# Optimization experiments

Hardware: AMD Instinct MI355X
Metric: run time of the kernel (lower is better)

The kernel has to match this reference:

```python
import jax, jax.numpy as jnp
from jax import lax
import numpy as np

D_MODEL = 1024
BATCH = 4
SEQ = 8192
DEPTH = 1

EPS = 1e-6
D_FF = 2816
Q_BLOCK = 128
NEG = -1e30
FORCE_SCORE = 1e4
NSA_HEADS = 8
NSA_KV_GROUPS = 2
NSA_HPG = NSA_HEADS // NSA_KV_GROUPS
NSA_DK = 64
NSA_DV = 64
CMP_LEN = 32
CMP_STRIDE = 16
CMP_HID = 256
SEL_LEN = 64
SEL_TOPK = 16
WINDOW = 512
MLA_HEADS = 8
MLA_NOPE = 64
MLA_ROPE = 32
MLA_V = 64
MLA_Q_RANK = 256
MLA_KV_RANK = 128
ROPE_THETA = 10000.0
IN_SIZES = (NSA_HEADS * NSA_DK, 6 * NSA_KV_GROUPS * NSA_DK, 3 * NSA_HEADS, MLA_Q_RANK, MLA_KV_RANK, MLA_ROPE, 2 * D_MODEL)
D_IN = sum(IN_SIZES)


def rms_norm(x, g):
    xf = x.astype(jnp.float32)
    y = xf * lax.rsqrt(jnp.mean(xf * xf, axis=-1, keepdims=True) + EPS)
    return (y * g.astype(jnp.float32)).astype(x.dtype)


def swiglu(x, w_gate, w_up, w_down):
    return (jax.nn.silu(x @ w_gate) * (x @ w_up)) @ w_down


def masked_softmax(s, mask):
    s = jnp.where(mask, s, NEG)
    m = jnp.max(s, axis=-1, keepdims=True)
    e = jnp.exp(s - m) * mask
    return e / jnp.maximum(jnp.sum(e, axis=-1, keepdims=True), 1e-30)


def alibi_slopes(n):
    return (2.0 ** (-8.0 * np.arange(1, n + 1, dtype=np.float32) / n)).astype(np.float32)


def apply_rope(x, pos):
    half = x.shape[-1] // 2
    freqs = jnp.asarray(ROPE_THETA ** (-np.arange(half, dtype=np.float32) / half), jnp.float32)
    ang = pos.astype(jnp.float32)[:, None] * freqs[None, :]
    cos = jnp.cos(ang)[None, :, None, :]
    sin = jnp.sin(ang)[None, :, None, :]
    xf = x.astype(jnp.float32)
    x1, x2 = xf[..., :half], xf[..., half:]
    return jnp.concatenate([x1 * cos - x2 * sin, x1 * sin + x2 * cos], axis=-1).astype(x.dtype)


def nsa_compress(kv, pos_emb, w1, w2):
    b, s, g, d = kv.shape
    n_c = (s - CMP_LEN) // CMP_STRIDE + 1
    idx = np.arange(n_c)[:, None] * CMP_STRIDE + np.arange(CMP_LEN)[None, :]
    blocks = kv[:, idx] + pos_emb[None, None, :, None, :]
    blocks = blocks.transpose(0, 1, 3, 2, 4).reshape(b, n_c, g, CMP_LEN * d)
    return jax.nn.gelu(blocks @ w1) @ w2


def nsa_attention(q, k_cmp, v_cmp, k_slc, v_slc, k_win, v_win, branch_gates,
                  cmp_pos_k, cmp_w1_k, cmp_w2_k, cmp_pos_v, cmp_w1_v, cmp_w2_v):
    b, s, h, d = q.shape
    g, hg = NSA_KV_GROUPS, NSA_HPG
    n_c = (s - CMP_LEN) // CMP_STRIDE + 1
    n_sel = s // SEL_LEN
    top_k = min(SEL_TOPK, n_sel)
    n_tok = top_k * SEL_LEN
    kc = nsa_compress(k_cmp, cmp_pos_k, cmp_w1_k, cmp_w2_k)
    vc = nsa_compress(v_cmp, cmp_pos_v, cmp_w1_v, cmp_w2_v)
    cmp_end = jnp.asarray(np.arange(n_c) * CMP_STRIDE + CMP_LEN - 1, jnp.int32)
    c0 = np.arange(n_c) * CMP_STRIDE
    s0 = np.arange(n_sel) * SEL_LEN
    overlap = np.clip(np.minimum(c0[:, None] + CMP_LEN, s0[None, :] + SEL_LEN)
                      - np.maximum(c0[:, None], s0[None, :]), 0, None)
    overlap = jnp.asarray(overlap / CMP_LEN, jnp.float32)
    ks_blocks = k_slc.reshape(b, n_sel, SEL_LEN, g, d).transpose(0, 3, 1, 2, 4)
    vs_blocks = v_slc.reshape(b, n_sel, SEL_LEN, g, NSA_DV).transpose(0, 3, 1, 2, 4)
    kw = jnp.pad(k_win, ((0, 0), (WINDOW, 0), (0, 0), (0, 0)))
    vw = jnp.pad(v_win, ((0, 0), (WINDOW, 0), (0, 0), (0, 0)))
    qg = (q * NSA_DK ** -0.5).reshape(b, s, g, hg, d)
    gates = jax.nn.sigmoid(branch_gates.astype(jnp.float32)).reshape(b, s, g, hg, 3)
    slopes = jnp.asarray(alibi_slopes(h)).reshape(g, hg)[None, :, :, None, None]
    gather_blocks = jax.vmap(jax.vmap(lambda blk, ix: blk[ix]))
    sel_offsets = jnp.arange(SEL_LEN)
    blk_ids = jnp.arange(n_sel)
    win_offsets = jnp.arange(Q_BLOCK + WINDOW) - WINDOW

    def one_block(qi):
        q0 = qi * Q_BLOCK
        t = q0 + jnp.arange(Q_BLOCK)
        qb = lax.dynamic_slice_in_dim(qg, q0, Q_BLOCK, axis=1)
        gb = lax.dynamic_slice_in_dim(gates, q0, Q_BLOCK, axis=1)
        dist_c = t[:, None] - cmp_end[None, :]
        s_c = jnp.einsum('btghd,bigd->bghti', qb, kc).astype(jnp.float32) - slopes * dist_c.astype(jnp.float32)
        p_c = masked_softmax(s_c, dist_c >= 0)
        o_c = jnp.einsum('bghti,bigd->btghd', p_c.astype(vc.dtype), vc)
        imp = jnp.einsum('bghti,ij->bgtj', p_c, overlap)
        cur = (t // SEL_LEN)[:, None]
        forced = (blk_ids[None, :] == 0) | (blk_ids[None, :] == cur) | (blk_ids[None, :] == cur - 1)
        imp = jnp.where(blk_ids[None, :] <= cur, jnp.where(forced, FORCE_SCORE, imp), NEG)
        _, sel = lax.top_k(imp, top_k)
        ksel = gather_blocks(ks_blocks, sel).reshape(b, g, Q_BLOCK, n_tok, d)
        vsel = gather_blocks(vs_blocks, sel).reshape(b, g, Q_BLOCK, n_tok, NSA_DV)
        pos_s = (sel[..., None] * SEL_LEN + sel_offsets).reshape(b, g, Q_BLOCK, n_tok)
        dist_s = (t[None, None, :, None] - pos_s)[:, :, None]
        s_s = jnp.einsum('btghd,bgtnd->bghtn', qb, ksel).astype(jnp.float32) - slopes * dist_s.astype(jnp.float32)
        p_s = masked_softmax(s_s, dist_s >= 0)
        o_s = jnp.einsum('bghtn,bgtnd->btghd', p_s.astype(vsel.dtype), vsel)
        kwb = lax.dynamic_slice_in_dim(kw, q0, Q_BLOCK + WINDOW, axis=1)
        vwb = lax.dynamic_slice_in_dim(vw, q0, Q_BLOCK + WINDOW, axis=1)
        pos_w = q0 + win_offsets
        dist_w = t[:, None] - pos_w[None, :]
        mask_w = (dist_w >= 0) & (dist_w < WINDOW) & (pos_w[None, :] >= 0)
        s_w = jnp.einsum('btghd,bsgd->bghts', qb, kwb).astype(jnp.float32) - slopes * dist_w.astype(jnp.float32)
        p_w = masked_softmax(s_w, mask_w)
        o_w = jnp.einsum('bghts,bsgd->btghd', p_w.astype(vwb.dtype), vwb)
        o = gb[..., 0:1] * o_c + gb[..., 1:2] * o_s + gb[..., 2:3] * o_w
        return o.astype(q.dtype).reshape(b, Q_BLOCK, h * NSA_DV)

    out = lax.map(one_block, jnp.arange(s // Q_BLOCK))
    return out.transpose(1, 0, 2, 3).reshape(b, s, h * NSA_DV)


def mla_attention(c_q, c_kv, k_pe, q_norm_g, w_uq, kv_norm_g, w_ukv):
    b, s, _ = c_q.shape
    h = MLA_HEADS
    pos = jnp.arange(s)
    q = (rms_norm(c_q, q_norm_g) @ w_uq).reshape(b, s, h, MLA_NOPE + MLA_ROPE)
    kv = (rms_norm(c_kv, kv_norm_g) @ w_ukv).reshape(b, s, h, MLA_NOPE + MLA_V)
    q_pe = apply_rope(q[..., MLA_NOPE:], pos)
    k_rot = apply_rope(k_pe[:, :, None, :], pos)
    qf = jnp.concatenate([q[..., :MLA_NOPE], q_pe], axis=-1) * (MLA_NOPE + MLA_ROPE) ** -0.5
    k = jnp.concatenate([kv[..., :MLA_NOPE], jnp.broadcast_to(k_rot, (b, s, h, MLA_ROPE))], axis=-1)
    v = kv[..., MLA_NOPE:]

    def one_block(qi):
        q0 = qi * Q_BLOCK
        t = q0 + jnp.arange(Q_BLOCK)
        qb = lax.dynamic_slice_in_dim(qf, q0, Q_BLOCK, axis=1)
        sc = jnp.einsum('bthd,bshd->bhts', qb, k).astype(jnp.float32)
        sc = jnp.where(pos[None, :] <= t[:, None], sc, NEG)
        p = jax.nn.softmax(sc, axis=-1)
        o = jnp.einsum('bhts,bshd->bthd', p.astype(v.dtype), v)
        return o.reshape(b, Q_BLOCK, h * MLA_V)

    out = lax.map(one_block, jnp.arange(s // Q_BLOCK))
    return out.transpose(1, 0, 2, 3).reshape(b, s, h * MLA_V)


def setup_inputs(seed: int = 0) -> dict:
    key = jax.random.key(seed)
    ks = jax.random.split(key, 32)

    def dense(k, shape, fan_in):
        return jax.random.normal(k, shape, jnp.float32) * fan_in ** -0.5

    def gain(k, n):
        return 1.0 + 0.05 * jax.random.normal(k, (n,), jnp.float32)

    d_nsa = NSA_HEADS * NSA_DV
    d_mla = MLA_HEADS * MLA_V
    return {
        'x': jax.random.normal(ks[0], (BATCH, SEQ, D_MODEL), jnp.float32),
        'ff1_pre_g': gain(ks[1], D_MODEL),
        'ff1_post_g': gain(ks[2], D_MODEL),
        'ff1_w_gate': dense(ks[3], (D_MODEL, D_FF), D_MODEL),
        'ff1_w_up': dense(ks[4], (D_MODEL, D_FF), D_MODEL),
        'ff1_w_down': dense(ks[5], (D_FF, D_MODEL), D_FF),
        'mix_pre_g': gain(ks[6], D_MODEL),
        'mix_post_g': gain(ks[7], D_MODEL),
        'w_in': dense(ks[8], (D_MODEL, D_IN), D_MODEL),
        'cmp_pos_k': 0.1 * jax.random.normal(ks[9], (CMP_LEN, NSA_DK), jnp.float32),
        'cmp_w1_k': dense(ks[10], (CMP_LEN * NSA_DK, CMP_HID), CMP_LEN * NSA_DK),
        'cmp_w2_k': dense(ks[11], (CMP_HID, NSA_DK), CMP_HID),
        'cmp_pos_v': 0.1 * jax.random.normal(ks[12], (CMP_LEN, NSA_DV), jnp.float32),
        'cmp_w1_v': dense(ks[13], (CMP_LEN * NSA_DV, CMP_HID), CMP_LEN * NSA_DV),
        'cmp_w2_v': dense(ks[14], (CMP_HID, NSA_DV), CMP_HID),
        'mla_q_norm_g': gain(ks[15], MLA_Q_RANK),
        'mla_w_uq': dense(ks[16], (MLA_Q_RANK, MLA_HEADS * (MLA_NOPE + MLA_ROPE)), MLA_Q_RANK),
        'mla_kv_norm_g': gain(ks[17], MLA_KV_RANK),
        'mla_w_ukv': dense(ks[18], (MLA_KV_RANK, MLA_HEADS * (MLA_NOPE + MLA_V)), MLA_KV_RANK),
        'w_proj_nsa': dense(ks[19], (d_nsa, D_MODEL), d_nsa),
        'w_proj_mla': dense(ks[20], (d_mla, D_MODEL), d_mla),
        'w_out': dense(ks[21], (D_MODEL, D_MODEL), D_MODEL),
        'ff2_pre_g': gain(ks[22], D_MODEL),
        'ff2_post_g': gain(ks[23], D_MODEL),
        'ff2_w_gate': dense(ks[24], (D_MODEL, D_FF), D_MODEL),
        'ff2_w_up': dense(ks[25], (D_MODEL, D_FF), D_MODEL),
        'ff2_w_down': dense(ks[26], (D_FF, D_MODEL), D_FF),
    }


def reference(x, ff1_pre_g, ff1_post_g, ff1_w_gate, ff1_w_up, ff1_w_down, mix_pre_g, mix_post_g, w_in,
              cmp_pos_k, cmp_w1_k, cmp_w2_k, cmp_pos_v, cmp_w1_v, cmp_w2_v,
              mla_q_norm_g, mla_w_uq, mla_kv_norm_g, mla_w_ukv, w_proj_nsa, w_proj_mla, w_out,
              ff2_pre_g, ff2_post_g, ff2_w_gate, ff2_w_up, ff2_w_down):
    b, s, _ = x.shape
    split_at = [int(v) for v in np.cumsum(IN_SIZES)[:-1]]
    for _layer in range(DEPTH):
        x = x + 0.5 * rms_norm(swiglu(rms_norm(x, ff1_pre_g), ff1_w_gate, ff1_w_up, ff1_w_down), ff1_post_g)
        hmix = rms_norm(x, mix_pre_g)
        z = hmix @ w_in
        q_nsa, kv_nsa, g_nsa, c_q, c_kv, k_pe, g_merge = jnp.split(z, split_at, axis=-1)
        q_nsa = q_nsa.reshape(b, s, NSA_HEADS, NSA_DK)
        kv_nsa = kv_nsa.reshape(b, s, 6, NSA_KV_GROUPS, NSA_DK)
        g_nsa = g_nsa.reshape(b, s, NSA_HEADS, 3)
        y_nsa = nsa_attention(q_nsa, kv_nsa[:, :, 0], kv_nsa[:, :, 1], kv_nsa[:, :, 2], kv_nsa[:, :, 3],
                              kv_nsa[:, :, 4], kv_nsa[:, :, 5], g_nsa,
# ... rest of the reference not shown
```

## Files before the change

### kernel.hip

```cpp
#include <hip/hip_runtime.h>
#include <hip/hip_cooperative_groups.h>
#include <cstdio>
#include <cstdint>
namespace cg = cooperative_groups;
namespace pg8 {
#define PG8_LAS __attribute__((address_space(3)))
typedef unsigned short bf16_t;
typedef short bf16x8 __attribute__((ext_vector_type(8)));
typedef float f32x4 __attribute__((ext_vector_type(4)));
typedef unsigned u32x4 __attribute__((ext_vector_type(4)));
constexpr int BM = 256, BK = 64, HALF = 128, HTB = HALF * BK * 2  , STAGE_BYTES = 8 * HTB, NXCD = 8, WGM = 8;

__host__ __device__ __forceinline__ int lds_byte(int r, int c) { const int st = (r >> 4) * 2 + (c >> 5), rr = r & 15, cc = c & 31, ob = rr * 64 + cc * 2; return st * 1024 + (ob ^ (((ob >> 9) & 1) << 5)); }
__host__ __device__ __forceinline__ void stage_rc(int b, int& R, int& C) { const int st = b / 1024, sb = b % 1024, swz = sb ^ (((sb >> 9) & 1) << 5); R = (st >> 1) * 16 + swz / 64; C = (st & 1) * 32 + (swz % 64) / 2; }
__host__ __device__ __forceinline__ int perm32(int rho) { const int n = rho >> 4, i = rho & 15; return 8 * (i >> 2) + 4 * n + (i & 3); }

struct Unit { int pm, pn; };
struct Gemm { const bf16_t* A; const bf16_t* Bt; int M, N, K; };

struct StaticOrder {
    int nM, nN, nwg, G, c;
    __host__ __device__ void init(int M, int N, int G_, int c_) { nM = M / BM; nN = N / BM; nwg = nM * nN; G = G_; c = c_; }
    __host__ __device__ bool next(int i, Unit& u) const {
        const long L = (long)i * G + c; if (L >= nwg) return false;
// ... 282 lines not shown
        const int pn = u.pn;
#pragma unroll
        for (int ai = 0; ai < 2; ++ai)
#pragma unroll
            for (int m = 0; m < 4; ++m) { const size_t row = EPI_ROW(ai, m);
#pragma unroll
                for (int bj = 0; bj < 2; ++bj)
#pragma unroll
                    for (int n = 0; n < 2; ++n) { const int cin = EPI_CIN(bj, n); f32x4 v = acc[ai][bj][m][n];
                        if ((pn == 3 || pn == 4) && bj == 1) {
                            bf16* vt = (pn == 3) ? VTS : VTW; const int b = (int)(row >> 13), s = (int)(row & 8191), cv = cin - 128;
#pragma unroll
                            for (int e = 0; e < 4; ++e) vt[((size_t)(b * 128 + cv + e)) * SEQ + s] = f2bf(v[e]);
                        } else {
                            bf16* dst;
                            if (pn < 2) { dst = QN + row * 512 + pn * 256 + cin; v = v * 0.125f; }
                            else if (pn < 7) dst = Z1 + row * Z1P + (pn - 2) * 256 + cin;
                            else dst = GM + row * 2048 + (pn - 7) * 256 + cin;
                            u32x2 w; w.x = cvtpk(v[0], v[1]); w.y = cvtpk(v[2], v[3]); *(u32x2*)dst = w;
                        } } }
    }
};
struct EpiGelu { static constexpr bool PERM = false, AFTER_DRAIN = false; bf16* O; int ldc;
    __device__ __forceinline__ void operator()(const f32x4 (&acc)[2][2][4][2], const Unit& u, int wr, int wc, int fr, int fq) const {
#pragma unroll
        for (int ai = 0; ai < 2; ++ai)
#pragma unroll
            for (int m = 0; m < 4; ++m) { bf16* rp = O + EPI_ROW(ai, m) * ldc + u.pn * 256;
#pragma unroll
                for (int bj = 0; bj < 2; ++bj)
#pragma unroll
                    for (int n = 0; n < 2; ++n) { const f32x4 v = acc[ai][bj][m][n];
                        u32x2 w; w.x = cvtpk(gelu_tanh(v[0]), gelu_tanh(v[1])); w.y = cvtpk(gelu_tanh(v[2]), gelu_tanh(v[3])); *(u32x2*)(rp + EPI_CIN(bj, n)) = w; } }
    }
};
struct EpiQup { static constexpr bool PERM = false, AFTER_DRAIN = false; bf16* QM;
    __device__ __forceinline__ void operator()(const f32x4 (&acc)[2][2][4][2], const Unit& u, int wr, int wc, int fr, int fq) const {
        const float sc = 0.10206207261596575f;
#pragma unroll
        for (int ai = 0; ai < 2; ++ai)
#pragma unroll
            for (int m = 0; m < 4; ++m) { bf16* rp = QM + EPI_ROW(ai, m) * 768 + u.pn * 256;
#pragma unroll
                for (int bj = 0; bj < 2; ++bj)
#pragma unroll
                    for (int n = 0; n < 2; ++n) { const f32x4 v = acc[ai][bj][m][n] * sc;
                        u32x2 w; w.x = cvtpk(v[0], v[1]); w.y = cvtpk(v[2], v[3]); *(u32x2*)(rp + EPI_CIN(bj, n)) = w; } }
    }
};
struct EpiKVup { static constexpr bool PERM = false, AFTER_DRAIN = false; bf16* KM; bf16* VTM;
    __device__ __forceinline__ void operator()(const f32x4 (&acc)[2][2][4][2], const Unit& u, int wr, int wc, int fr, int fq) const {
        const int pn = u.pn;
#pragma unroll
// ... 17 lines not shown
#pragma unroll
            for (int m = 0; m < 4; ++m) { const size_t row = EPI_ROW(ai, m);
#pragma unroll
                for (int bj = 0; bj < 2; ++bj)
#pragma unroll
                    for (int n = 0; n < 2; ++n) { const int col = u.pn * 256 + EPI_CIN(bj, n); const f32x4 v = acc[ai][bj][m][n];
                        const u32x2 gw = *(const u32x2*)(GM + row * 2048 + (SECOND ? 1024 : 0) + col);
                        float o0 = sigmoidf(bflo(gw.x)) * v[0], o1 = sigmoidf(bfhi(gw.x)) * v[1], o2 = sigmoidf(bflo(gw.y)) * v[2], o3 = sigmoidf(bfhi(gw.y)) * v[3];
                        bf16* dst = MG + row * DM + col;
                        if (SECOND) { const u32x2 pw = *(const u32x2*)dst; o0 += bflo(pw.x); o1 += bfhi(pw.x); o2 += bflo(pw.y); o3 += bfhi(pw.y); }
                        u32x2 w; w.x = cvtpk(o0, o1); w.y = cvtpk(o2, o3); *(u32x2*)dst = w; } }
    }
};

__device__ __forceinline__ int crow(int r, int hi) { return (r & 3) + 8 * (r >> 2) + 4 * hi; }
template <int ND0> __device__ __forceinline__ f32x16 qk_sub(const LAS char* Kt, int pitch, int sub, const bf16x8* qr, int r32, int hi) {
    f32x16 acc;
#pragma unroll
    for (int r = 0; r < 16; ++r) acc[r] = 0.f;
    const LAS char* kb = Kt + (sub * 32 + r32) * pitch + hi * 16;
#pragma unroll
    for (int d0 = 0; d0 < ND0; ++d0) { const bf16x8 kf = *(const LAS bf16x8*)(kb + d0 * 32); acc = __builtin_amdgcn_mfma_f32_32x32x16_bf16(kf, qr[d0], acc, 0, 0, 0); }
    return acc;
}
__device__ __forceinline__ void pv_sub(f32x16& o0, f32x16& o1, const LAS char* Vt, int sub, const f32x16& p, int r32, int hi) {
#pragma unroll
    for (int j = 0; j < 2; ++j) {
        u32x4 pw; pw.x = cvtpk(p[8 * j + 0], p[8 * j + 1]); pw.y = cvtpk(p[8 * j + 2], p[8 * j + 3]); pw.z = cvtpk(p[8 * j + 4], p[8 * j + 5]); pw.w = cvtpk(p[8 * j + 6], p[8 * j + 7]);
        const bf16x8 pb = __builtin_bit_cast(bf16x8, pw);
#pragma unroll
        for (int dblk = 0; dblk < 2; ++dblk) {
            const LAS char* vp = Vt + (32 * dblk + r32) * 136 + (32 * sub + 16 * j + 4 * hi) * 2;
            const u32x2 lo = *(const LAS u32x2*)vp, h2 = *(const LAS u32x2*)(vp + 16);
            u32x4 vw; vw.x = lo.x; vw.y = lo.y; vw.z = h2.x; vw.w = h2.y;
            const bf16x8 vf = __builtin_bit_cast(bf16x8, vw);
            if (dblk == 0) o0 = __builtin_amdgcn_mfma_f32_32x32x16_bf16(vf, pb, o0, 0, 0, 0); else o1 = __builtin_amdgcn_mfma_f32_32x32x16_bf16(vf, pb, o1, 0, 0, 0);
        }
    }
}
__device__ __forceinline__ void softmax_step(f32x16& s0, f32x16& s1, float& m, float& l, f32x16& o0, f32x16& o1) {
    float mx = fmaxf(s0[0], s1[0]);
#pragma unroll
    for (int r = 1; r < 16; ++r) mx = fmaxf(mx, fmaxf(s0[r], s1[r]));
    mx = fmaxf(mx, __shfl_xor(mx, 32));
    const float mn = fmaxf(m, mx), alpha = __expf(m - mn); m = mn;
    float sum = 0.f;
#pragma unroll
    for (int r = 0; r < 16; ++r) { const float p0 = s0[r] > -1e29f ? __expf(s0[r] - mn) : 0.f; const float p1 = s1[r] > -1e29f ? __expf(s1[r] - mn) : 0.f; s0[r] = p0; s1[r] = p1; sum += p0 + p1; }
    l = l * alpha + sum;
#pragma unroll
    for (int r = 0; r < 16; ++r) { o0[r] *= alpha; o1[r] *= alpha; }
}
__device__ __forceinline__ void zero16(f32x16& a) {
#pragma unroll
    for (int r = 0; r < 16; ++r) a[r] = 0.f;
}

__device__ __forceinline__ void mla_unit(int b, int h, int qb, const bf16* QM, const bf16* KM, const bf16* KR, const bf16* VTM, bf16* YM, LAS char* lds, const int wid, const int lane) {
    const int tid = wid * 64 + lane, r32 = lane & 31, hi = lane >> 5;
    const int q0 = qb * 256 + wid * 32, t = q0 + r32;
    const size_t rowq = (size_t)b * SEQ + t;
    bf16x8 qr[6];
#pragma unroll
    for (int d0 = 0; d0 < 6; ++d0) qr[d0] = *(const bf16x8*)(QM + rowq * 768 + h * 96 + d0 * 16 + hi * 8);
    {
        u32x4 a = __builtin_bit_cast(u32x4, qr[4]), bb = __builtin_bit_cast(u32x4, qr[5]);
        float x1[8] = {bflo(a.x), bfhi(a.x), bflo(a.y), bfhi(a.y), bflo(a.z), bfhi(a.z), bflo(a.w), bfhi(a.w)};
        float x2[8] = {bflo(bb.x), bfhi(bb.x), bflo(bb.y), bfhi(bb.y), bflo(bb.z), bfhi(bb.z), bflo(bb.w), bfhi(bb.w)};
#pragma unroll
        for (int e = 0; e < 8; ++e) { float cs, sn; rope_cs(t, 8 * hi + e, cs, sn); const float y1 = x1[e] * cs - x2[e] * sn, y2 = x1[e] * sn + x2[e] * cs; x1[e] = y1; x2[e] = y2; }
        a.x = cvtpk(x1[0], x1[1]); a.y = cvtpk(x1[2], x1[3]); a.z = cvtpk(x1[4], x1[5]); a.w = cvtpk(x1[6], x1[7]);
        bb.x = cvtpk(x2[0], x2[1]); bb.y = cvtpk(x2[2], x2[3]); bb.z = cvtpk(x2[4], x2[5]); bb.w = cvtpk(x2[6], x2[7]);
        qr[4] = __builtin_bit_cast(bf16x8, a); qr[5] = __builtin_bit_cast(bf16x8, bb);
    }
    float m = NEGF, l = 0.f; f32x16 o0, o1; zero16(o0); zero16(o1);
    const int NT = (qb + 1) * 4;
    const bf16* ksrc = KM + ((size_t)b * SEQ + (tid >> 3)) * 512 + h * 64 + (tid & 7) * 8;
    const bf16* rsrc = KR + ((size_t)b * SEQ + ((tid & 255) >> 2)) * 32 + (tid & 3) * 8;
    const bf16* vsrc = VTM + ((size_t)(b * 8 + h) * 64 + (tid >> 3)) * SEQ + (tid & 7) * 8;
    const int kdst = (tid >> 3) * 208 + (tid & 7) * 16, rdst = ((tid & 255) >> 2) * 208 + 128 + (tid & 3) * 16, vdst = (tid >> 3) * 136 + (tid & 7) * 16;
    u32x4 sk, sr, sv;
#define MLA_LOAD(it) do { sk = *(const u32x4*)(ksrc + (size_t)(it) * 64 * 512); if (tid < 256) sr = *(const u32x4*)(rsrc + (size_t)(it) * 64 * 32); sv = *(const u32x4*)(vsrc + (it) * 64); } while (0)
#define MLA_STORE(buf) do { *(LAS u32x4*)(lds + L_KB + (buf) * KB_SZ + kdst) = sk; if (tid < 256) *(LAS u32x4*)(lds + L_KB + (buf) * KB_SZ + rdst) = sr; \
        LAS char* vp_ = lds + L_VB + (buf) * VB_SZ + vdst; u32x2 a_; a_.x = sv.x; a_.y = sv.y; *(LAS u32x2*)vp_ = a_; a_.x = sv.z; a_.y = sv.w; *(LAS u32x2*)(vp_ + 8) = a_; } while (0)
    sr = (u32x4){0u, 0u, 0u, 0u};
    MLA_LOAD(0); MLA_STORE(0); __syncthreads();
    for (int it = 0; it < NT; ++it) {
        const bool more = it + 1 < NT;
        if (more) MLA_LOAD(it + 1);
        const int kv0 = it * 64;
        if (kv0 <= q0 + 31) {
            const LAS char* Kb = lds + L_KB + (it & 1) * KB_SZ; const LAS char* Vb = lds + L_VB + (it & 1) * VB_SZ;
            f32x16 s0 = qk_sub<6>(Kb, 208, 0, qr, r32, hi), s1 = qk_sub<6>(Kb, 208, 1, qr, r32, hi);
            if (kv0 + 63 > q0) {
#pragma unroll
                for (int r = 0; r < 16; ++r) { const int kp = kv0 + crow(r, hi); if (kp > t) s0[r] = NEGF; if (kp + 32 > t) s1[r] = NEGF; }
            }
            softmax_step(s0, s1, m, l, o0, o1);
            pv_sub(o0, o1, Vb, 0, s0, r32, hi); pv_sub(o0, o1, Vb, 1, s1, r32, hi);
        }
        if (more) MLA_STORE((it + 1) & 1);
        __syncthreads();
    }
#undef MLA_LOAD
#undef MLA_STORE
    l += __shfl_xor(l, 32);
    const float inv = 1.f / l;
    bf16* orow = YM + rowq * 512 + h * 64 + 4 * hi;
#pragma unroll
    for (int a = 0; a < 4; ++a) {
        u32x2 w; w.x = cvtpk(o0[4 * a] * inv, o0[4 * a + 1] * inv); w.y = cvtpk(o0[4 * a + 2] * inv, o0[4 * a + 3] * inv); *(u32x2*)(orow + 8 * a) = w;
        w.x = cvtpk(o1[4 * a] * inv, o1[4 * a + 1] * inv); w.y = cvtpk(o1[4 * a + 2] * inv, o1[4 * a + 3] * inv); *(u32x2*)(orow + 32 + 8 * a) = w;
    }
}

__device__ __forceinline__ int next_set(unsigned long long u0, unsigned long long u1, int from) {
    if (from < 64) { const unsigned long long x = u0 >> from; if (x) return from + __builtin_ctzll(x); from = 64; }
    if (from < 128) { const unsigned long long x = u1 >> (from - 64); if (x) return from + __builtin_ctzll(x); }
    return 128;
}
__device__ __forceinline__ void nsa_unit(int b, int g, int tile, bf16* QN  , const bf16* Z1, const bf16* KC, const bf16* VCT, const bf16* VTS, const bf16* VTW, LAS char* lds, const int wid, const int lane) {
    const int tid = wid * 64 + lane, r32 = lane & 31, hi = lane >> 5;
    const int t0 = tile * 64, cur = tile, tl = r32 >> 2, hh = r32 & 3, head = 4 * g + hh, tok = 8 * wid + tl, t = t0 + tok, bg = b * 2 + g;
    const size_t rowq = (size_t)b * SEQ + t;
    bf16x8 qr[4];
#pragma unroll
    for (int d0 = 0; d0 < 4; ++d0) qr[d0] = *(const bf16x8*)(QN + rowq * 512 + head * 64 + d0 * 16 + hi * 8);
    const float slope = __builtin_amdgcn_exp2f(-(float)(head + 1));
    const bf16* gz = Z1 + rowq * Z1P + 1184 + head * 3;
    const float g0 = sigmoidf(bf2f(gz[0])), g1 = sigmoidf(bf2f(gz[1])), g2 = sigmoidf(bf2f(gz[2]));
    LAS float* imp = (LAS float*)(lds + L_IMP);
    LAS unsigned* selm = (LAS unsigned*)(lds + L_SELM);
    LAS unsigned* wun = (LAS unsigned*)(lds + L_WUN);
    for (int i = lane; i < 8 * IMP_P; i += 64) imp[8 * wid * IMP_P + i] = 0.f;
    f32x16 out0, out1; zero16(out0); zero16(out1);
    const int krow = tid >> 3, kch = tid & 7;
    const int kdst = krow * 144 + kch * 16, vdst = krow * 136 + kch * 16;
    u32x4 sk, sv;
#define NSA_STORE(buf, withv) do { *(LAS u32x4*)(lds + L_KB + (buf) * KB_SZ + kdst) = sk; if (withv) { LAS char* vp_ = lds + L_VB + (buf) * VB_SZ + vdst; u32x2 a_; a_.x = sv.x; a_.y = sv.y; *(LAS u32x2*)vp_ = a_; a_.x = sv.z; a_.y = sv.w; *(LAS u32x2*)(vp_ + 8) = a_; } } while (0)

    const int ncmp = t0 / 16 + 3, nct = (ncmp + 63) / 64;
    const bf16* kcsrc = KC + ((size_t)bg * 512 + krow) * 64 + kch * 8;
    const bf16* vcsrc = VCT + ((size_t)bg * 64 + krow) * 512 + kch * 8;
    float mc = NEGF, lc = 0.f;
    {
        sk = *(const u32x4*)kcsrc; NSA_STORE(0, false); __syncthreads();
        for (int it = 0; it < nct; ++it) {
            const bool more = it + 1 < nct;
            if (more) sk = *(const u32x4*)(kcsrc + (size_t)(it + 1) * 64 * 64);
            const LAS char* Kb = lds + L_KB + (it & 1) * KB_SZ;
            f32x16 s0 = qk_sub<4>(Kb, 144, 0, qr, r32, hi), s1 = qk_sub<4>(Kb, 144, 1, qr, r32, hi);
            float mx = NEGF;
#pragma unroll
            for (int r = 0; r < 16; ++r) { const int i0 = it * 64 + crow(r, hi); const int d0_ = t - (16 * i0 + 31), d1_ = d0_ - 512;
                s0[r] = d0_ >= 0 ? s0[r] - slope * (float)d0_ : NEGF; s1[r] = d1_ >= 0 ? s1[r] - slope * (float)d1_ : NEGF; mx = fmaxf(mx, fmaxf(s0[r], s1[r])); }
            mx = fmaxf(mx, __shfl_xor(mx, 32));
            const float mn = fmaxf(mc, mx), alpha = __expf(mc - mn); mc = mn;
            float sum = 0.f;
#pragma unroll
            for (int r = 0; r < 16; ++r) { sum += (s0[r] > -1e29f ? __expf(s0[r] - mn) : 0.f) + (s1[r] > -1e29f ? __expf(s1[r] - mn) : 0.f); }
            lc = lc * alpha + sum;
            if (more) NSA_STORE((it + 1) & 1, false);
            __syncthreads();
        }
        lc += __shfl_xor(lc, 32);
    }
    {
        const float invl = 1.f / fmaxf(lc, 1e-30f);
        f32x16 o0, o1; zero16(o0); zero16(o1);
        sk = *(const u32x4*)kcsrc; sv = *(const u32x4*)vcsrc; NSA_STORE(0, true); __syncthreads();
        for (int it = 0; it < nct; ++it) {
            const bool more = it + 1 < nct;
            if (more) { sk = *(const u32x4*)(kcsrc + (size_t)(it + 1) * 64 * 64); sv = *(const u32x4*)(vcsrc + (it + 1) * 64); }
            const LAS char* Kb = lds + L_KB + (it & 1) * KB_SZ; const LAS char* Vb = lds + L_VB + (it & 1) * VB_SZ;
            f32x16 s0 = qk_sub<4>(Kb, 144, 0, qr, r32, hi), s1 = qk_sub<4>(Kb, 144, 1, qr, r32, hi);
#pragma unroll
            for (int r = 0; r < 16; ++r) { const int i0 = it * 64 + crow(r, hi); const int d0_ = t - (16 * i0 + 31), d1_ = d0_ - 512;
                s0[r] = d0_ >= 0 ? __expf(s0[r] - slope * (float)d0_ - mc) * invl : 0.f; s1[r] = d1_ >= 0 ? __expf(s1[r] - slope * (float)d1_ - mc) * invl : 0.f; }
            pv_sub(o0, o1, Vb, 0, s0, r32, hi); pv_sub(o0, o1, Vb, 1, s1, r32, hi);
#pragma unroll
            for (int sub = 0; sub < 2; ++sub) {
                f32x16 ps = sub ? s1 : s0;
#pragma unroll
                for (int r = 0; r < 16; ++r) { ps[r] += __shfl_xor(ps[r], 1); ps[r] += __shfl_xor(ps[r], 2); }
                LAS float* row = imp + tok * IMP_P + (it * 64 + sub * 32) / 4 + hi;
                if (hh == 0) {
#pragma unroll
                    for (int a = 0; a < 4; ++a) row[2 * a] += (ps[4 * a] + ps[4 * a + 1]) + (ps[4 * a + 2] + 0.5f * ps[4 * a + 3]);
                }
                LDS_WAIT();
                if (hh == 0) {
#pragma unroll
                    for (int a = 0; a < 4; ++a) row[2 * a + 1] += 0.5f * ps[4 * a + 3];
                }
                LDS_WAIT();
            }
            if (more) NSA_STORE((it + 1) & 1, true);
            __syncthreads();
        }
#pragma unroll
        for (int r = 0; r < 16; ++r) { out0[r] += g0 * o0[r]; out1[r] += g0 * o1[r]; }
    }
    {
        const int nlast = cur - 2;
        for (int tk = 0; tk < 8; ++tk) {
            const LAS float* row = imp + (8 * wid + tk) * IMP_P;
            const int j0 = lane, j1 = lane + 64; const float v0 = row[j0], v1 = row[j1];
            int c0 = 0, c1 = 0;
            for (int jj = 1; jj <= nlast; ++jj) { const float x = row[jj]; c0 += (x > v0 || (x == v0 && jj < j0)) ? 1 : 0; c1 += (x > v1 || (x == v1 && jj < j1)) ? 1 : 0; }
            const bool s0 = j0 >= 1 && j0 <= nlast && c0 < 13, s1 = j1 <= nlast && c1 < 13;
            unsigned long long m0 = __ballot(s0), m1 = __ballot(s1);
            m0 |= 1ull;
            if (cur < 64) m0 |= 1ull << cur; else m1 |= 1ull << (cur - 64);
            if (cur >= 1) { if (cur - 1 < 64) m0 |= 1ull << (cur - 1); else m1 |= 1ull << (cur - 65); }
            if (lane == 0) { selm[(8 * wid + tk) * 4 + 0] = (unsigned)m0; selm[(8 * wid + tk) * 4 + 1] = (unsigned)(m0 >> 32); selm[(8 * wid + tk) * 4 + 2] = (unsigned)m1; selm[(8 * wid + tk) * 4 + 3] = (unsigned)(m1 >> 32); }
        }
        LDS_WAIT();
        if (lane < 4) { unsigned x = 0; for (int tk = 0; tk < 8; ++tk) x |= selm[(8 * wid + tk) * 4 + lane]; wun[wid * 4 + lane] = x; }
        __syncthreads();
    }
    const unsigned long long tm0 = (unsigned long long)selm[tok * 4 + 0] | ((unsigned long long)selm[tok * 4 + 1] << 32), tm1 = (unsigned long long)selm[tok * 4 + 2] | ((unsigned long long)selm[tok * 4 + 3] << 32);
    unsigned long long wu0, wu1, gu0 = 0, gu1 = 0;
    {
        const unsigned a0 = __builtin_amdgcn_readfirstlane(wun[wid * 4 + 0]), a1 = __builtin_amdgcn_readfirstlane(wun[wid * 4 + 1]), a2 = __builtin_amdgcn_readfirstlane(wun[wid * 4 + 2]), a3 = __builtin_amdgcn_readfirstlane(wun[wid * 4 + 3]);
        wu0 = (unsigned long long)a0 | ((unsigned long long)a1 << 32); wu1 = (unsigned long long)a2 | ((unsigned long long)a3 << 32);
        for (int w = 0; w < 8; ++w) {
            const unsigned b0 = __builtin_amdgcn_readfirstlane(wun[w * 4 + 0]), b1 = __builtin_amdgcn_readfirstlane(wun[w * 4 + 1]), b2 = __builtin_amdgcn_readfirstlane(wun[w * 4 + 2]), b3 = __builtin_amdgcn_readfirstlane(wun[w * 4 + 3]);
            gu0 |= (unsigned long long)b0 | ((unsigned long long)b1 << 32); gu1 |= (unsigned long long)b2 | ((unsigned long long)b3 << 32);
        }
    }
    {
        const bf16* ksrc = Z1 + ((size_t)b * SEQ + krow) * Z1P + 256 + g * 64 + kch * 8;
        const bf16* vsrc = VTS + ((size_t)(b * 128 + g * 64 + krow)) * SEQ + kch * 8;
        float m = NEGF, l = 0.f; f32x16 o0, o1; zero16(o0); zero16(o1);
        int j = next_set(gu0, gu1, 0);
        sk = *(const u32x4*)(ksrc + (size_t)j * 64 * Z1P); sv = *(const u32x4*)(vsrc + j * 64); NSA_STORE(0, true); __syncthreads();
        int par = 0;
        while (j < 128) {
            const int nj = next_set(gu0, gu1, j + 1);
            const bool more = nj < 128;
            if (more) { sk = *(const u32x4*)(ksrc + (size_t)nj * 64 * Z1P); sv = *(const u32x4*)(vsrc + nj * 64); }
            const bool wsel = ((j < 64 ? (wu0 >> j) : (wu1 >> (j - 64))) & 1ull) != 0;
            if (wsel) {
                const LAS char* Kb = lds + L_KB + par * KB_SZ; const LAS char* Vb = lds + L_VB + par * VB_SZ;
                f32x16 s0 = qk_sub<4>(Kb, 144, 0, qr, r32, hi), s1 = qk_sub<4>(Kb, 144, 1, qr, r32, hi);
                const bool tsel = ((j < 64 ? (tm0 >> j) : (tm1 >> (j - 64))) & 1ull) != 0;
#pragma unroll
                for (int r = 0; r < 16; ++r) { const int d0_ = t - (j * 64 + crow(r, hi)), d1_ = d0_ - 32;
                    s0[r] = (tsel && d0_ >= 0) ? s0[r] - slope * (float)d0_ : NEGF; s1[r] = (tsel && d1_ >= 0) ? s1[r] - slope * (float)d1_ : NEGF; }
                softmax_step(s0, s1, m, l, o0, o1);
                pv_sub(o0, o1, Vb, 0, s0, r32, hi); pv_sub(o0, o1, Vb, 1, s1, r32, hi);
            }
            if (more) NSA_STORE(par ^ 1, true);
            __syncthreads();
            par ^= 1; j = nj;
        }
        l += __shfl_xor(l, 32);
        const float sc = g1 / fmaxf(l, 1e-30f);
#pragma unroll
        for (int r = 0; r < 16; ++r) { out0[r] += sc * o0[r]; out1[r] += sc * o1[r]; }
    }
    {
        const bf16* ksrc = Z1 + ((size_t)b * SEQ + krow) * Z1P + 512 + g * 64 + kch * 8;
        const bf16* vsrc = VTW + ((size_t)(b * 128 + g * 64 + krow)) * SEQ + kch * 8;
        float m = NEGF, l = 0.f; f32x16 o0, o1; zero16(o0); zero16(o1);
        const int kt_first = (t0 >= 512) ? (t0 - 512) / 64 : 0, kt_last = t0 / 64;
        sk = *(const u32x4*)(ksrc + (size_t)kt_first * 64 * Z1P); sv = *(const u32x4*)(vsrc + kt_first * 64); NSA_STORE(0, true); __syncthreads();
        int par = 0;
        for (int kt = kt_first; kt <= kt_last; ++kt) {
            const bool more = kt < kt_last;
            if (more) { sk = *(const u32x4*)(ksrc + (size_t)(kt + 1) * 64 * Z1P); sv = *(const u32x4*)(vsrc + (kt + 1) * 64); }
            const LAS char* Kb = lds + L_KB + par * KB_SZ; const LAS char* Vb = lds + L_VB + par * VB_SZ;
            f32x16 s0 = qk_sub<4>(Kb, 144, 0, qr, r32, hi), s1 = qk_sub<4>(Kb, 144, 1, qr, r32, hi);
#pragma unroll
            for (int r = 0; r < 16; ++r) { const int d0_ = t - (kt * 64 + crow(r, hi)), d1_ = d0_ - 32;
                s0[r] = (d0_ >= 0 && d0_ < 512) ? s0[r] - slope * (float)d0_ : NEGF; s1[r] = (d1_ >= 0 && d1_ < 512) ? s1[r] - slope * (float)d1_ : NEGF; }
            softmax_step(s0, s1, m, l, o0, o1);
            pv_sub(o0, o1, Vb, 0, s0, r32, hi); pv_sub(o0, o1, Vb, 1, s1, r32, hi);
            if (more) NSA_STORE(par ^ 1, true);
            __syncthreads();
            par ^= 1;
        }
        l += __shfl_xor(l, 32);
        const float sc = g2 / fmaxf(l, 1e-30f);
#pragma unroll
        for (int r = 0; r < 16; ++r) { out0[r] += sc * o0[r]; out1[r] += sc * o1[r]; }
    }
#undef NSA_STORE
    bf16* orow = QN + rowq * 512 + head * 64 + 4 * hi;
#pragma unroll
    for (int a = 0; a < 4; ++a) {
        u32x2 w; w.x = cvtpk(out0[4 * a], out0[4 * a + 1]); w.y = cvtpk(out0[4 * a + 2], out0[4 * a + 3]); *(u32x2*)(orow + 8 * a) = w;
// ... 75 lines not shown
        transpose_mat(in[I_WPM], 1024, MapPlain{}, 512, 1024, WPM, scr, gw, NGW, lane);
        transpose_mat(in[I_WOUT], 1024, MapPlain{}, 1024, 1024, WOUT, scr, gw, NGW, lane);
        transpose_mat(in[I_WUQ], 768, MapPlain{}, 256, 768, WUQ, scr, gw, NGW, lane);
        transpose_mat(in[I_WUKV], 1024, MapUkv{}, 128, 1024, WUKV, scr, gw, NGW, lane);
        transpose_mat(in[I_CW1K], 256, MapPlain{}, 2048, 256, CW1K, scr, gw, NGW, lane);
        transpose_mat(in[I_CW1V], 256, MapPlain{}, 2048, 256, CW1V, scr, gw, NGW, lane);
        for (int m = gw; m < MTOK; m += NGW) { const f32x4* xr = (const f32x4*)(in[I_X] + (size_t)m * DM) + lane; f32x4 v[4];
#pragma unroll
            for (int j = 0; j < 4; ++j) v[j] = xr[64 * j];
            rms_row_to_bf16(v, in[I_F1PRE], A1 + (size_t)m * DM, lane); }
        __syncthreads();
    }
    SEAM(0);
    if (IN(1)) GEMM_CALL(EpiSwiglu, A1, WGU1, MTOK, 5632, 1024, c, (EpiSwiglu{H}));
    SEAM(1);
    if (IN(2)) GEMM_CALL(EpiF32, H, WD1, MTOK, 1024, 2816, c, (EpiF32{F, DM}));
    SEAM(2);
    if (IN(3)) { IDS(); rowop<true>(F, in[I_X], 0.5f, in[I_F1POST], X, in[I_MPRE], A1, gw, NGW, lane); }
    SEAM(3);
    if (IN(4)) GEMM_CALL(EpiWin, A1, WIN, MTOK, 3840, 1024, c, (EpiWin{QN, Z1, GM, VTS, VTW}));
    SEAM(4);
    if (IN(5)) {
        IDS();
        for (int ch = gt; ch < 2 * 4096 * 256; ch += NGT) {
            const int kv = ch >> 20, r = (ch >> 8) & 4095, c8 = ch & 255, l = c8 >> 3, d0 = (c8 & 7) * 8, bgi = r >> 9, i = r & 511, b = bgi >> 1, g = bgi & 1;
            u32x4 o = (u32x4){0u, 0u, 0u, 0u};
            if (i < 511) {
                const u32x4 z = *(const u32x4*)(Z1 + ((size_t)b * SEQ + 16 * i + l) * Z1P + kv * 128 + g * 64 + d0);
                const float* pe = (kv ? in[I_CPV] : in[I_CPK]) + l * 64 + d0; const f32x4 p0 = *(const f32x4*)pe, p1 = *(const f32x4*)(pe + 4);
                o.x = cvtpk(bflo(z.x) + p0.x, bfhi(z.x) + p0.y); o.y = cvtpk(bflo(z.y) + p0.z, bfhi(z.y) + p0.w); o.z = cvtpk(bflo(z.z) + p1.x, bfhi(z.z) + p1.y); o.w = cvtpk(bflo(z.w) + p1.z, bfhi(z.w) + p1.w);
// ... 23 lines not shown
    if (IN(7)) {
        IDS();
        for (int idx = gt; idx < 2 * 4096 * 64; idx += NGT) {
            const int kv = idx >> 18, r = (idx >> 6) & 4095, d = idx & 63;
            const bf16* hrow = (kv ? HV : HK) + (size_t)r * 256; const float* w2 = (kv ? in[I_CW2V] : in[I_CW2K]) + d;
            float acc = 0.f;
            for (int j8 = 0; j8 < 32; ++j8) { const u32x4 hw = *(const u32x4*)(hrow + j8 * 8); const float* wp = w2 + (size_t)j8 * 8 * 64;
                acc += bflo(hw.x) * wp[0] + bfhi(hw.x) * wp[64] + bflo(hw.y) * wp[128] + bfhi(hw.y) * wp[192] + bflo(hw.z) * wp[256] + bfhi(hw.z) * wp[320] + bflo(hw.w) * wp[384] + bfhi(hw.w) * wp[448]; }
            if (kv == 0) KC[(size_t)r * 64 + d] = f2bf(acc); else VCT[((size_t)(r >> 9) * 64 + d) * 512 + (r & 511)] = f2bf(acc);
        }
    }
    SEAM(7);
    if (IN(8)) {
        IDS();
        LAS char* al = (LAS char*)lds;
        for (int i = 0; i * G < 1024; ++i) { const int p = (i & 1) ? (G - 1 - c) : c, uu = i * G + p;
            if (uu < 1024) { const int qb = 31 - (uu >> 5), bh = uu & 31;
#ifndef NO_MLA
 mla_unit(bh >> 3, bh & 7, qb, QM, KM, KR, VTM, YM, al, wave, lane);
#endif
 } }
        for (int i = 0; i * G < 1024; ++i) { const int p = (i & 1) ? (G - 1 - c) : c, uu = i * G + p;
            if (uu < 1024) { const int tile = 127 - (uu >> 3), bgi = uu & 7;
#ifndef NO_NSA
 nsa_unit(bgi >> 1, bgi & 1, tile, QN, Z1, KC, VCT, VTS, VTW, al, wave, lane);
#endif
 } }
    }
    SEAM(8);
    if (IN(9)) {
// ... 82 lines not shown
```

Baseline: 3.487 ms.

## Use exp2-domain softmax with lazy max rescaling and bias folded into MFMA

Query scales absorb log2(e), so the attention kernels can call the hardware exp2 directly instead of __expf. The online softmax now uses a lazy reference max that only rescales when a wave's tile max passes a threshold. The ALiBi bias and max subtraction are preloaded into the MFMA accumulator, and the per-element causal and window masks run only on boundary tiles. This cuts VALU work in the MLA and NSA inner loops. The cost is added numerical-range risk from the deferred rescale, a few unroll pragmas in the top-k scan, and ifdef-guarded probe loops.

```diff
diff --git a/kernel.hip b/kernel.hip
--- a/kernel.hip
+++ b/kernel.hip
@@ -320,7 +320,7 @@
                             for (int e = 0; e < 4; ++e) vt[((size_t)(b * 128 + cv + e)) * SEQ + s] = f2bf(v[e]);
                         } else {
                             bf16* dst;
-                            if (pn < 2) { dst = QN + row * 512 + pn * 256 + cin; v = v * 0.125f; }
+                            if (pn < 2) { dst = QN + row * 512 + pn * 256 + cin; v = v * 0.18033688011112042f; }
                             else if (pn < 7) dst = Z1 + row * Z1P + (pn - 2) * 256 + cin;
                             else dst = GM + row * 2048 + (pn - 7) * 256 + cin;
                             u32x2 w; w.x = cvtpk(v[0], v[1]); w.y = cvtpk(v[2], v[3]); *(u32x2*)dst = w;
@@ -342,7 +342,7 @@
 };
 struct EpiQup { static constexpr bool PERM = false, AFTER_DRAIN = false; bf16* QM;
     __device__ __forceinline__ void operator()(const f32x4 (&acc)[2][2][4][2], const Unit& u, int wr, int wc, int fr, int fq) const {
-        const float sc = 0.10206207261596575f;
+        const float sc = 0.14724445614104196f;
 #pragma unroll
         for (int ai = 0; ai < 2; ++ai)
 #pragma unroll
@@ -390,14 +390,16 @@
 };
 
 __device__ __forceinline__ int crow(int r, int hi) { return (r & 3) + 8 * (r >> 2) + 4 * hi; }
-template <int ND0> __device__ __forceinline__ f32x16 qk_sub(const LAS char* Kt, int pitch, int sub, const bf16x8* qr, int r32, int hi) {
-    f32x16 acc;
-#pragma unroll
-    for (int r = 0; r < 16; ++r) acc[r] = 0.f;
+template <int ND0> __device__ __forceinline__ f32x16 qk_sub(const LAS char* Kt, int pitch, int sub, const bf16x8* qr, const f32x16& cin, int r32, int hi) {
+    f32x16 acc = cin;
     const LAS char* kb = Kt + (sub * 32 + r32) * pitch + hi * 16;
 #pragma unroll
     for (int d0 = 0; d0 < ND0; ++d0) { const bf16x8 kf = *(const LAS bf16x8*)(kb + d0 * 32); acc = __builtin_amdgcn_mfma_f32_32x32x16_bf16(kf, qr[d0], acc, 0, 0, 0); }
     return acc;
+}
+__device__ __forceinline__ void fill16(f32x16& a, float v) {
+#pragma unroll
+    for (int r = 0; r < 16; ++r) a[r] = v;
 }
 __device__ __forceinline__ void pv_sub(f32x16& o0, f32x16& o1, const LAS char* Vt, int sub, const f32x16& p, int r32, int hi) {
 #pragma unroll
@@ -414,18 +416,24 @@
         }
     }
 }
-__device__ __forceinline__ void softmax_step(f32x16& s0, f32x16& s1, float& m, float& l, f32x16& o0, f32x16& o1) {
+__device__ __forceinline__ bool sm_tile(f32x16& s0, f32x16& s1, float& mref, float& thr, float& l, f32x16& o0, f32x16& o1) {
     float mx = fmaxf(s0[0], s1[0]);
 #pragma unroll
     for (int r = 1; r < 16; ++r) mx = fmaxf(mx, fmaxf(s0[r], s1[r]));
     mx = fmaxf(mx, __shfl_xor(mx, 32));
-    const float mn = fmaxf(m, mx), alpha = __expf(m - mn); m = mn;
+    bool ch = false;
+    if (__any(mx > thr)) {
+        const bool up = mx > thr; const float d = up ? mx : 0.f; const float alpha = (thr > 0.f) ? __builtin_amdgcn_exp2f(-d) : 1.f;
+        mref += d; thr = up ? 8.f : thr; l *= alpha;
+#pragma unroll
+        for (int r = 0; r < 16; ++r) { o0[r] *= alpha; o1[r] *= alpha; s0[r] -= d; s1[r] -= d; }
+        ch = true;
+    }
     float sum = 0.f;
 #pragma unroll
-    for (int r = 0; r < 16; ++r) { const float p0 = s0[r] > -1e29f ? __expf(s0[r] - mn) : 0.f; const float p1 = s1[r] > -1e29f ? __expf(s1[r] - mn) : 0.f; s0[r] = p0; s1[r] = p1; sum += p0 + p1; }
-    l = l * alpha + sum;
-#pragma unroll
-    for (int r = 0; r < 16; ++r) { o0[r] *= alpha; o1[r] *= alpha; }
+    for (int r = 0; r < 16; ++r) { s0[r] = __builtin_amdgcn_exp2f(s0[r]); s1[r] = __builtin_amdgcn_exp2f(s1[r]); sum += s0[r] + s1[r]; }
+    l += sum;
+    return ch;
 }
 __device__ __forceinline__ void zero16(f32x16& a) {
 #pragma unroll
@@ -449,7 +457,7 @@
         bb.x = cvtpk(x2[0], x2[1]); bb.y = cvtpk(x2[2], x2[3]); bb.z = cvtpk(x2[4], x2[5]); bb.w = cvtpk(x2[6], x2[7]);
         qr[4] = __builtin_bit_cast(bf16x8, a); qr[5] = __builtin_bit_cast(bf16x8, bb);
     }
-    float m = NEGF, l = 0.f; f32x16 o0, o1; zero16(o0); zero16(o1);
+    float mref = 0.f, thr = -1e29f, l = 0.f; f32x16 o0, o1, cinit; zero16(o0); zero16(o1); zero16(cinit);
     const int NT = (qb + 1) * 4;
     const bf16* ksrc = KM + ((size_t)b * SEQ + (tid >> 3)) * 512 + h * 64 + (tid & 7) * 8;
     const bf16* rsrc = KR + ((size_t)b * SEQ + ((tid & 255) >> 2)) * 32 + (tid & 3) * 8;
@@ -467,12 +475,12 @@
         const int kv0 = it * 64;
         if (kv0 <= q0 + 31) {
             const LAS char* Kb = lds + L_KB + (it & 1) * KB_SZ; const LAS char* Vb = lds + L_VB + (it & 1) * VB_SZ;
-            f32x16 s0 = qk_sub<6>(Kb, 208, 0, qr, r32, hi), s1 = qk_sub<6>(Kb, 208, 1, qr, r32, hi);
+            f32x16 s0 = qk_sub<6>(Kb, 208, 0, qr, cinit, r32, hi), s1 = qk_sub<6>(Kb, 208, 1, qr, cinit, r32, hi);
             if (kv0 + 63 > q0) {
 #pragma unroll
                 for (int r = 0; r < 16; ++r) { const int kp = kv0 + crow(r, hi); if (kp > t) s0[r] = NEGF; if (kp + 32 > t) s1[r] = NEGF; }
             }
-            softmax_step(s0, s1, m, l, o0, o1);
+            if (sm_tile(s0, s1, mref, thr, l, o0, o1)) fill16(cinit, -mref);
             pv_sub(o0, o1, Vb, 0, s0, r32, hi); pv_sub(o0, o1, Vb, 1, s1, r32, hi);
         }
         if (more) MLA_STORE((it + 1) & 1);
@@ -502,7 +510,8 @@
     bf16x8 qr[4];
 #pragma unroll
     for (int d0 = 0; d0 < 4; ++d0) qr[d0] = *(const bf16x8*)(QN + rowq * 512 + head * 64 + d0 * 16 + hi * 8);
-    const float slope = __builtin_amdgcn_exp2f(-(float)(head + 1));
+    const float slope = __builtin_amdgcn_exp2f(-(float)(head + 1)) * 1.4426950408889634f;
+    f32x16 czero; zero16(czero);
     const bf16* gz = Z1 + rowq * Z1P + 1184 + head * 3;
     const float g0 = sigmoidf(bf2f(gz[0])), g1 = sigmoidf(bf2f(gz[1])), g2 = sigmoidf(bf2f(gz[2]));
     LAS float* imp = (LAS float*)(lds + L_IMP);
@@ -525,16 +534,16 @@
             const bool more = it + 1 < nct;
             if (more) sk = *(const u32x4*)(kcsrc + (size_t)(it + 1) * 64 * 64);
             const LAS char* Kb = lds + L_KB + (it & 1) * KB_SZ;
-            f32x16 s0 = qk_sub<4>(Kb, 144, 0, qr, r32, hi), s1 = qk_sub<4>(Kb, 144, 1, qr, r32, hi);
+            f32x16 s0 = qk_sub<4>(Kb, 144, 0, qr, czero, r32, hi), s1 = qk_sub<4>(Kb, 144, 1, qr, czero, r32, hi);
             float mx = NEGF;
 #pragma unroll
             for (int r = 0; r < 16; ++r) { const int i0 = it * 64 + crow(r, hi); const int d0_ = t - (16 * i0 + 31), d1_ = d0_ - 512;
                 s0[r] = d0_ >= 0 ? s0[r] - slope * (float)d0_ : NEGF; s1[r] = d1_ >= 0 ? s1[r] - slope * (float)d1_ : NEGF; mx = fmaxf(mx, fmaxf(s0[r], s1[r])); }
             mx = fmaxf(mx, __shfl_xor(mx, 32));
-            const float mn = fmaxf(mc, mx), alpha = __expf(mc - mn); mc = mn;
+            const float mn = fmaxf(mc, mx), alpha = __builtin_amdgcn_exp2f(mc - mn); mc = mn;
             float sum = 0.f;
 #pragma unroll
-            for (int r = 0; r < 16; ++r) { sum += (s0[r] > -1e29f ? __expf(s0[r] - mn) : 0.f) + (s1[r] > -1e29f ? __expf(s1[r] - mn) : 0.f); }
+            for (int r = 0; r < 16; ++r) { sum += (s0[r] > -1e29f ? __builtin_amdgcn_exp2f(s0[r] - mn) : 0.f) + (s1[r] > -1e29f ? __builtin_amdgcn_exp2f(s1[r] - mn) : 0.f); }
             lc = lc * alpha + sum;
             if (more) NSA_STORE((it + 1) & 1, false);
             __syncthreads();
@@ -549,10 +558,10 @@
             const bool more = it + 1 < nct;
             if (more) { sk = *(const u32x4*)(kcsrc + (size_t)(it + 1) * 64 * 64); sv = *(const u32x4*)(vcsrc + (it + 1) * 64); }
             const LAS char* Kb = lds + L_KB + (it & 1) * KB_SZ; const LAS char* Vb = lds + L_VB + (it & 1) * VB_SZ;
-            f32x16 s0 = qk_sub<4>(Kb, 144, 0, qr, r32, hi), s1 = qk_sub<4>(Kb, 144, 1, qr, r32, hi);
+            f32x16 s0 = qk_sub<4>(Kb, 144, 0, qr, czero, r32, hi), s1 = qk_sub<4>(Kb, 144, 1, qr, czero, r32, hi);
 #pragma unroll
             for (int r = 0; r < 16; ++r) { const int i0 = it * 64 + crow(r, hi); const int d0_ = t - (16 * i0 + 31), d1_ = d0_ - 512;
-                s0[r] = d0_ >= 0 ? __expf(s0[r] - slope * (float)d0_ - mc) * invl : 0.f; s1[r] = d1_ >= 0 ? __expf(s1[r] - slope * (float)d1_ - mc) * invl : 0.f; }
+                s0[r] = d0_ >= 0 ? __builtin_amdgcn_exp2f(s0[r] - slope * (float)d0_ - mc) * invl : 0.f; s1[r] = d1_ >= 0 ? __builtin_amdgcn_exp2f(s1[r] - slope * (float)d1_ - mc) * invl : 0.f; }
             pv_sub(o0, o1, Vb, 0, s0, r32, hi); pv_sub(o0, o1, Vb, 1, s1, r32, hi);
 #pragma unroll
             for (int sub = 0; sub < 2; ++sub) {
@@ -579,10 +588,12 @@
     }
     {
         const int nlast = cur - 2;
+#pragma unroll 1
         for (int tk = 0; tk < 8; ++tk) {
             const LAS float* row = imp + (8 * wid + tk) * IMP_P;
             const int j0 = lane, j1 = lane + 64; const float v0 = row[j0], v1 = row[j1];
             int c0 = 0, c1 = 0;
+#pragma unroll 2
             for (int jj = 1; jj <= nlast; ++jj) { const float x = row[jj]; c0 += (x > v0 || (x == v0 && jj < j0)) ? 1 : 0; c1 += (x > v1 || (x == v1 && jj < j1)) ? 1 : 0; }
             const bool s0 = j0 >= 1 && j0 <= nlast && c0 < 13, s1 = j1 <= nlast && c1 < 13;
             unsigned long long m0 = __ballot(s0), m1 = __ballot(s1);
@@ -608,7 +619,8 @@
     {
         const bf16* ksrc = Z1 + ((size_t)b * SEQ + krow) * Z1P + 256 + g * 64 + kch * 8;
         const bf16* vsrc = VTS + ((size_t)(b * 128 + g * 64 + krow)) * SEQ + kch * 8;
-        float m = NEGF, l = 0.f; f32x16 o0, o1; zero16(o0); zero16(o1);
+        float mref = 0.f, thr = -1e29f, l = 0.f; f32x16 o0, o1; zero16(o0); zero16(o1);
+        const float sl4 = slope * (float)(4 * hi);
         int j = next_set(gu0, gu1, 0);
         sk = *(const u32x4*)(ksrc + (size_t)j * 64 * Z1P); sv = *(const u32x4*)(vsrc + j * 64); NSA_STORE(0, true); __syncthreads();
         int par = 0;
@@ -619,12 +631,16 @@
             const bool wsel = ((j < 64 ? (wu0 >> j) : (wu1 >> (j - 64))) & 1ull) != 0;
             if (wsel) {
                 const LAS char* Kb = lds + L_KB + par * KB_SZ; const LAS char* Vb = lds + L_VB + par * VB_SZ;
-                f32x16 s0 = qk_sub<4>(Kb, 144, 0, qr, r32, hi), s1 = qk_sub<4>(Kb, 144, 1, qr, r32, hi);
                 const bool tsel = ((j < 64 ? (tm0 >> j) : (tm1 >> (j - 64))) & 1ull) != 0;
-#pragma unroll
-                for (int r = 0; r < 16; ++r) { const int d0_ = t - (j * 64 + crow(r, hi)), d1_ = d0_ - 32;
-                    s0[r] = (tsel && d0_ >= 0) ? s0[r] - slope * (float)d0_ : NEGF; s1[r] = (tsel && d1_ >= 0) ? s1[r] - slope * (float)d1_ : NEGF; }
-                softmax_step(s0, s1, m, l, o0, o1);
+                f32x16 cin; fill16(cin, tsel ? (sl4 - mref - slope * (float)(t - j * 64)) : NEGF);
+                f32x16 s0 = qk_sub<4>(Kb, 144, 0, qr, cin, r32, hi), s1 = qk_sub<4>(Kb, 144, 1, qr, cin, r32, hi);
+#pragma unroll
+                for (int r = 0; r < 16; ++r) { s0[r] = __builtin_fmaf(slope, (float)((r & 3) + 8 * (r >> 2)), s0[r]); s1[r] = __builtin_fmaf(slope, (float)((r & 3) + 8 * (r >> 2) + 32), s1[r]); }
+                if (j == cur) {
+#pragma unroll
+                    for (int r = 0; r < 16; ++r) { const int d0_ = t - (j * 64 + crow(r, hi)); if (d0_ < 0) s0[r] = NEGF; if (d0_ < 32) s1[r] = NEGF; }
+                }
+                sm_tile(s0, s1, mref, thr, l, o0, o1);
                 pv_sub(o0, o1, Vb, 0, s0, r32, hi); pv_sub(o0, o1, Vb, 1, s1, r32, hi);
             }
             if (more) NSA_STORE(par ^ 1, true);
@@ -639,7 +655,9 @@
     {
         const bf16* ksrc = Z1 + ((size_t)b * SEQ + krow) * Z1P + 512 + g * 64 + kch * 8;
         const bf16* vsrc = VTW + ((size_t)(b * 128 + g * 64 + krow)) * SEQ + kch * 8;
-        float m = NEGF, l = 0.f; f32x16 o0, o1; zero16(o0); zero16(o1);
+        float mref = 0.f, thr = -1e29f, l = 0.f; f32x16 o0, o1; zero16(o0); zero16(o1);
+        const float sl4 = slope * (float)(4 * hi);
+        const int tw0 = t0 + 8 * wid;
         const int kt_first = (t0 >= 512) ? (t0 - 512) / 64 : 0, kt_last = t0 / 64;
         sk = *(const u32x4*)(ksrc + (size_t)kt_first * 64 * Z1P); sv = *(const u32x4*)(vsrc + kt_first * 64); NSA_STORE(0, true); __syncthreads();
         int par = 0;
@@ -647,11 +665,16 @@
             const bool more = kt < kt_last;
             if (more) { sk = *(const u32x4*)(ksrc + (size_t)(kt + 1) * 64 * Z1P); sv = *(const u32x4*)(vsrc + (kt + 1) * 64); }
             const LAS char* Kb = lds + L_KB + par * KB_SZ; const LAS char* Vb = lds + L_VB + par * VB_SZ;
-            f32x16 s0 = qk_sub<4>(Kb, 144, 0, qr, r32, hi), s1 = qk_sub<4>(Kb, 144, 1, qr, r32, hi);
-#pragma unroll
-            for (int r = 0; r < 16; ++r) { const int d0_ = t - (kt * 64 + crow(r, hi)), d1_ = d0_ - 32;
-                s0[r] = (d0_ >= 0 && d0_ < 512) ? s0[r] - slope * (float)d0_ : NEGF; s1[r] = (d1_ >= 0 && d1_ < 512) ? s1[r] - slope * (float)d1_ : NEGF; }
-            softmax_step(s0, s1, m, l, o0, o1);
+            f32x16 cin; fill16(cin, sl4 - mref - slope * (float)(t - kt * 64));
+            f32x16 s0 = qk_sub<4>(Kb, 144, 0, qr, cin, r32, hi), s1 = qk_sub<4>(Kb, 144, 1, qr, cin, r32, hi);
+#pragma unroll
+            for (int r = 0; r < 16; ++r) { s0[r] = __builtin_fmaf(slope, (float)((r & 3) + 8 * (r >> 2)), s0[r]); s1[r] = __builtin_fmaf(slope, (float)((r & 3) + 8 * (r >> 2) + 32), s1[r]); }
+            if (kt * 64 + 63 > tw0 || kt * 64 < tw0 + 7 - 511) {
+#pragma unroll
+                for (int r = 0; r < 16; ++r) { const int d0_ = t - (kt * 64 + crow(r, hi)), d1_ = d0_ - 32;
+                    if (!(d0_ >= 0 && d0_ < 512)) s0[r] = NEGF; if (!(d1_ >= 0 && d1_ < 512)) s1[r] = NEGF; }
+            }
+            sm_tile(s0, s1, mref, thr, l, o0, o1);
             pv_sub(o0, o1, Vb, 0, s0, r32, hi); pv_sub(o0, o1, Vb, 1, s1, r32, hi);
             if (more) NSA_STORE(par ^ 1, true);
             __syncthreads();
@@ -757,6 +780,10 @@
     SEAM(0);
     if (IN(1)) GEMM_CALL(EpiSwiglu, A1, WGU1, MTOK, 5632, 1024, c, (EpiSwiglu{H}));
     SEAM(1);
+#ifdef PROBE_FFN2
+    if (IN(2)) GEMM_CALL(EpiF32, H, WD1, MTOK, 1024, 2816, c, (EpiF32{F, DM}));
+    if (IN(1)) GEMM_CALL(EpiSwiglu, A1, WGU1, MTOK, 5632, 1024, c, (EpiSwiglu{H}));
+#endif
     if (IN(2)) GEMM_CALL(EpiF32, H, WD1, MTOK, 1024, 2816, c, (EpiF32{F, DM}));
     SEAM(2);
     if (IN(3)) { IDS(); rowop<true>(F, in[I_X], 0.5f, in[I_F1POST], X, in[I_MPRE], A1, gw, NGW, lane); }
@@ -810,6 +837,9 @@
     if (IN(8)) {
         IDS();
         LAS char* al = (LAS char*)lds;
+#ifdef PROBE_MLA2
+        for (int rep_ = 0; rep_ < 2; ++rep_)
+#endif
         for (int i = 0; i * G < 1024; ++i) { const int p = (i & 1) ? (G - 1 - c) : c, uu = i * G + p;
             if (uu < 1024) { const int qb = 31 - (uu >> 5), bh = uu & 31;
 #ifndef NO_MLA
```

Result: faster. 3.348 ms (-4.0%).
